# Performance work log

Hardware: AMD Instinct MI355X
Metric: run time of the kernel (lower is better)

The kernel has to match this reference:

```python
"""Hybrid decoder trunk: DEPTH post-norm (DeepNorm) layers, each made of a parallel-branch
token-mixer sub-layer followed by a conv-gated MLP sub-layer.

Token-mixer sub-layer (all branches read the same residual stream x, which is the
output of the previous LayerNorm):
  one combined input projection x @ w_in whose columns are partitioned into
    MoBA q/k/v (8 heads x 64), dilated-attention q/k/v (12 heads x 64 in 3 dilation
    groups), short-conv B / C / h (512 channels) and 3 per-channel gate logits (3 x D).
  A: MoBA block-sparse causal attention (block 256, top-3 past blocks + own block, gathered).
  B: short gated causal depthwise conv  y = B * conv3(C * h).
  C: LongNet dilated sliding-window attention, groups (128,1), (512,4), (2048,16),
     group outputs combined per position with weights proportional to their softmax
     denominators (softmax over the groups' log-sum-exp).
  Each branch is projected to D_MODEL, merged with sigmoid gates, then one output projection.
Channel mixer: SwiGLU MLP with a causal depthwise width-3 conv after the up-projection.
Residual: x <- LayerNorm(alpha * x + sublayer(x)), alpha = (2*DEPTH)^(1/4).
No positional encoding (NoPE).

Input  x: (BATCH, SEQ, D_MODEL) float32.  Output: (BATCH, SEQ, D_MODEL).
"""
import jax, jax.numpy as jnp
from jax import lax
import numpy as np

D_MODEL = 1024
BATCH = 2
SEQ = 8192
DEPTH = 2

HEAD_DIM = 64
MOBA_HEADS = 8
MOBA_BLOCK = 256
MOBA_TOPK = 3
MOBA_QCHUNK = 128
MOBA_W = MOBA_HEADS * HEAD_DIM
DIL_GROUPS = ((128, 1), (512, 4), (2048, 16))
DIL_HEADS_PER_GROUP = 4
DIL_HEADS = DIL_HEADS_PER_GROUP * len(DIL_GROUPS)
DIL_W = DIL_HEADS * HEAD_DIM
DIL_OUT_W = DIL_HEADS_PER_GROUP * HEAD_DIM
CONV_WIDTH = 512
CONV_K = 3
N_BRANCH = 3
SPLIT_SIZES = (MOBA_W, MOBA_W, MOBA_W, DIL_W, DIL_W, DIL_W,
               CONV_WIDTH, CONV_WIDTH, CONV_WIDTH, N_BRANCH * D_MODEL)
IN_COLS = sum(SPLIT_SIZES)
D_FF = 2816
FFN_CONV_K = 3
DN_ALPHA = (2 * DEPTH) ** 0.25
DN_BETA = (8 * DEPTH) ** -0.25
LN_EPS = 1e-5


def layer_norm(x, g, b):
    xf = x.astype(jnp.float32)
    mu = jnp.mean(xf, axis=-1, keepdims=True)
    var = jnp.mean(jnp.square(xf - mu), axis=-1, keepdims=True)
    return ((xf - mu) * lax.rsqrt(var + LN_EPS)).astype(x.dtype) * g + b


def causal_dwconv(u, w):
    """Causal depthwise conv over positions. u: (B,S,C), w: (K,C); y_t = sum_j w_j u_{t-j}."""
    k = w.shape[0]
    s = u.shape[1]
    up = jnp.pad(u, ((0, 0), (k - 1, 0), (0, 0)))
    y = up[:, k - 1:k - 1 + s] * w[0]
    for j in range(1, k):
        y = y + up[:, k - 1 - j:k - 1 - j + s] * w[j]
    return y


def moba_attention(q, k, v):
    """MoBA causal attention. q,k,v: (B,S,H,Dh) -> (B,S,H*Dh)."""
    b, s, h, dh = q.shape
    nb = -(-s // MOBA_BLOCK)
    sp = nb * MOBA_BLOCK
    pad = ((0, 0), (0, sp - s), (0, 0), (0, 0))
    q, k, v = (jnp.pad(t, pad).transpose(0, 2, 1, 3) for t in (q, k, v))
    kb = k.reshape(b, h, nb, MOBA_BLOCK, dh)
    vb = v.reshape(b, h, nb, MOBA_BLOCK, dh)
    scale = HEAD_DIM ** -0.5
    kmean = jnp.mean(kb, axis=3)
    gate = jnp.einsum('bhsd,bhnd->bhsn', q, kmean).astype(jnp.float32)
    q_blk = jnp.arange(sp) // MOBA_BLOCK
    past = jnp.arange(nb)[None, :] < q_blk[:, None]
    gate = jnp.where(past, gate, -jnp.inf)
    n_sel = max(1, min(MOBA_TOPK, nb - 1))
    _, sel = lax.top_k(gate, n_sel)
    sel_valid = sel < q_blk[:, None]

    nc = sp // MOBA_QCHUNK
    qc_len = MOBA_QCHUNK

    def to_chunks(t):
        t = t.reshape(b, h, nc, qc_len, *t.shape[3:])
        return jnp.moveaxis(t, 2, 0)

    bi = jnp.arange(b)[:, None, None, None]
    hi = jnp.arange(h)[None, :, None, None]
    n_g = n_sel * MOBA_BLOCK

    def chunk_attn(args):
        qc, selc, validc, c = args
        q_pos = c * qc_len + jnp.arange(qc_len)
        blk = (c * qc_len) // MOBA_BLOCK
        kg = kb[bi, hi, selc]
        vg = vb[bi, hi, selc]
        ko = lax.dynamic_index_in_dim(kb, blk, axis=2, keepdims=False)
        vo = lax.dynamic_index_in_dim(vb, blk, axis=2, keepdims=False)
        s_sel = jnp.einsum('bhqd,bhqknd->bhqkn', qc, kg).astype(jnp.float32) * scale
        s_sel = jnp.where(validc[..., None], s_sel, -jnp.inf).reshape(b, h, qc_len, n_g)
        s_own = jnp.einsum('bhqd,bhnd->bhqn', qc, ko).astype(jnp.float32) * scale
        k_pos = blk * MOBA_BLOCK + jnp.arange(MOBA_BLOCK)
        s_own = jnp.where(k_pos[None, :] <= q_pos[:, None], s_own, -jnp.inf)
        p = jax.nn.softmax(jnp.concatenate([s_sel, s_own], axis=-1), axis=-1).astype(v.dtype)
        p_sel = p[..., :n_g].reshape(b, h, qc_len, n_sel, MOBA_BLOCK)
        return (jnp.einsum('bhqkn,bhqknd->bhqd', p_sel, vg)
                + jnp.einsum('bhqn,bhnd->bhqd', p[..., n_g:], vo))

    out = lax.map(chunk_attn, (to_chunks(q), to_chunks(sel), to_chunks(sel_valid),
                               jnp.arange(nc)))
    out = jnp.moveaxis(out, 0, 2).reshape(b, h, sp, dh)[:, :, :s]
    return out.transpose(0, 2, 1, 3).reshape(b, s, h * dh)


def dilated_group_attention(q, k, v, window, dilation):
    """Causal dilated sliding window: query t attends t - m*dilation, m = 0..window/dilation.
    q,k,v: (B,S,Hg,Dh) -> out (B,S,Hg,Dh), lse (B,S,Hg)."""
    b, s, h, dh = q.shape
    span = window // dilation
    blk = span
    l = s // dilation
    nb = -(-l // blk)
    lp = nb * blk
    scale = HEAD_DIM ** -0.5

    def split(t):
        t = t.reshape(b, l, dilation, h, dh).transpose(0, 2, 3, 1, 4)
        return jnp.pad(t, ((0, 0), (0, 0), (0, 0), (0, lp - l), (0, 0)))

    def band(t):
        tb = t.reshape(b, dilation, h, nb, blk, dh)
        prev = jnp.pad(tb, ((0, 0), (0, 0), (0, 0), (1, 0), (0, 0), (0, 0)))[:, :, :, :-1]
        return jnp.concatenate([prev, tb], axis=4)

    qs, ks, vs = split(q), split(k), split(v)
    qb = qs.reshape(b, dilation, h, nb, blk, dh)
    kb, vb = band(ks), band(vs)
    sc = jnp.einsum('brhnqd,brhnkd->brhnqk', qb, kb).astype(jnp.float32) * scale
    q_pos = jnp.arange(nb)[:, None, None] * blk + jnp.arange(blk)[None, :, None]
    k_pos = jnp.arange(nb)[:, None, None] * blk - blk + jnp.arange(2 * blk)[None, None, :]
    dist = q_pos - k_pos
    mask = (dist >= 0) & (dist <= span) & (k_pos >= 0)
    sc = jnp.where(mask, sc, -jnp.inf)
    lse = jax.nn.logsumexp(sc, axis=-1)
    p = jnp.exp(sc - lse[..., None]).astype(v.dtype)
    o = jnp.einsum('brhnqk,brhnkd->brhnqd', p, vb)

    def merge(t):
        t = t.reshape(b, dilation, h, lp, *t.shape[5:])[:, :, :, :l]
        t = jnp.moveaxis(t, 3, 1)
        return t.reshape(b, s, h, *t.shape[4:])

    return merge(o), merge(lse)


def dilated_mixture(q, k, v):
    """q,k,v: (B,S,DIL_HEADS,Dh) -> (B,S,DIL_OUT_W); groups combined by softmax denominators."""
    b, s = q.shape[:2]
    outs, lses = [], []
    for g, (window, dilation) in enumerate(DIL_GROUPS):
        hs = slice(g * DIL_HEADS_PER_GROUP, (g + 1) * DIL_HEADS_PER_GROUP)
        o, lse = dilated_group_attention(q[:, :, hs], k[:, :, hs], v[:, :, hs], window, dilation)
        outs.append(o)
        lses.append(lse)
    wts = jax.nn.softmax(jnp.stack(lses, axis=0), axis=0).astype(q.dtype)
    out = jnp.einsum('gbsh,gbshd->bshd', wts, jnp.stack(outs, axis=0))
    return out.reshape(b, s, DIL_OUT_W)


def mixer_sublayer(x, w_in, w_short_conv, w_moba_proj, w_dil_proj, w_conv_proj, w_mix_out):
    b, s, _ = x.shape
    split_points = tuple(int(i) for i in np.cumsum(SPLIT_SIZES)[:-1])
    qa, ka, va, qd, kd, vd, b_gate, c_gate, hc, gate_logits = jnp.split(
        x @ w_in, split_points, axis=-1)
    heads = lambda t, n: t.reshape(b, s, n, HEAD_DIM)
    y_moba = moba_attention(heads(qa, MOBA_HEADS), heads(ka, MOBA_HEADS), heads(va, MOBA_HEADS))
    y_conv = b_gate * causal_dwconv(c_gate * hc, w_short_conv)
    y_dil = dilated_mixture(heads(qd, DIL_HEADS), heads(kd, DIL_HEADS), heads(vd, DIL_HEADS))
    gates = jax.nn.sigmoid(gate_logits).reshape(b, s, N_BRANCH, D_MODEL)
    merged = (gates[:, :, 0] * (y_moba @ w_moba_proj)
              + gates[:, :, 1] * (y_conv @ w_conv_proj)
              + gates[:, :, 2] * (y_dil @ w_dil_proj))
    return merged @ w_mix_out


def conv_ffn_sublayer(x, w_up, w_ffn_conv, b_ffn_conv, w_down):
    u = causal_dwconv(x @ w_up, w_ffn_conv) + b_ffn_conv
    gate, val = jnp.split(u, 2, axis=-1)
    return (jax.nn.silu(gate) * val) @ w_down


def setup_inputs(seed: int = 0) -> dict:
    key = jax.random.key(seed)
    ks = jax.random.split(key, 16)
    nrm = lambda k, shape, sc: jax.random.normal(k, shape, jnp.float32) * sc
    L = DEPTH
    return {
        "x": nrm(ks[0], (BATCH, SEQ, D_MODEL), 1.0),
        "w_in": nrm(ks[1], (L, D_MODEL, IN_COLS), D_MODEL ** -0.5),
        "w_short_conv": nrm(ks[2], (L, CONV_K, CONV_WIDTH), CONV_K ** -0.5),
        "w_moba_proj": nrm(ks[3], (L, MOBA_W, D_MODEL), MOBA_W ** -0.5),
        "w_dil_proj": nrm(ks[4], (L, DIL_OUT_W, D_MODEL), DIL_OUT_W ** -0.5),
        "w_conv_proj": nrm(ks[5], (L, CONV_WIDTH, D_MODEL), CONV_WIDTH ** -0.5),
        "w_mix_out": nrm(ks[6], (L, D_MODEL, D_MODEL), DN_BETA * D_MODEL ** -0.5),
        "ln1_g": 1.0 + nrm(ks[7], (L, D_MODEL), 0.02),
        "ln1_b": nrm(ks[8], (L, D_MODEL), 0.02),
        "w_up": nrm(ks[9], (L, D_MODEL, 2 * D_FF), D_MODEL ** -0.5),
        "w_ffn_conv": nrm(ks[10], (L, FFN_CONV_K, 2 * D_FF), FFN_CONV_K ** -0.5),
        "b_ffn_conv": nrm(ks[11], (L, 2 * D_FF), 0.02),
        "w_down": nrm(ks[12], (L, D_FF, D_MODEL), DN_BETA * D_FF ** -0.5),
        "ln2_g": 1.0 + nrm(ks[13], (L, D_MODEL), 0.02),
        "ln2_b": nrm(ks[14], (L, D_MODEL), 0.02),
    }


def reference(x, w_in, w_short_conv, w_moba_proj, w_dil_proj, w_conv_proj, w_mix_out,
              ln1_g, ln1_b, w_up, w_ffn_conv, b_ffn_conv, w_down, ln2_g, ln2_b):
    for l in range(DEPTH):
        mix = mixer_sublayer(x, w_in[l], w_short_conv[l], w_moba_proj[l], w_dil_proj[l],
                             w_conv_proj[l], w_mix_out[l])
        x = layer_norm(DN_ALPHA * x + mix, ln1_g[l], ln1_b[l])
        ffn = conv_ffn_sublayer(x, w_up[l], w_ffn_conv[l], b_ffn_conv[l], w_down[l])
        x = layer_norm(DN_ALPHA * x + ffn, ln2_g[l], ln2_b[l])
    return x
```

## Files before the change

kernel.hip:

```cpp
#include <hip/hip_runtime.h>
#include <hip/hip_cooperative_groups.h>
#include <cstdio>
#include <cstdint>
namespace cg = cooperative_groups;

#define LAS __attribute__((address_space(3)))
#define GAS __attribute__((address_space(1)))
typedef unsigned short bf16_t;
typedef short bf16x8 __attribute__((ext_vector_type(8)));
typedef short s16x4 __attribute__((ext_vector_type(4)));
typedef float f32x4 __attribute__((ext_vector_type(4)));
typedef float f32x16 __attribute__((ext_vector_type(16)));
typedef unsigned u32x4 __attribute__((ext_vector_type(4)));
typedef unsigned u32x2 __attribute__((ext_vector_type(2)));
typedef float f32x2_t __attribute__((ext_vector_type(2)));
typedef __bf16 bf16x2_t __attribute__((ext_vector_type(2)));

constexpr int M_TOK = 16384, SEQ = 8192, DM = 1024, INC = 8448, DFF = 2816, DFF2 = 5632;
constexpr float LN_EPS = 1e-5f;
constexpr float DN_ALPHA = 1.41421356237f;
constexpr int NPH_LAYER = 14, NPH = 2 * NPH_LAYER;

constexpr size_t MiB = 1u << 20;
constexpr size_t W_IN = 1 * MiB;
constexpr size_t W_MOBA = W_IN + (size_t)INC * DM * 2;
constexpr size_t W_CONV = W_MOBA + 1024 * 512 * 2;
constexpr size_t W_DIL = W_CONV + 1024 * 512 * 2;
constexpr size_t W_MIX = W_DIL + 1024 * 256 * 2;
constexpr size_t W_UP = W_MIX + 1024 * 1024 * 2;
constexpr size_t W_DOWN = W_UP + (size_t)DFF2 * DM * 2;
constexpr size_t W_END = W_DOWN + (size_t)DM * DFF * 2;
constexpr size_t WS_XB = W_END;
constexpr size_t WS_KMEAN = WS_XB + 32 * MiB;
constexpr size_t WS_LSE = WS_KMEAN + 131072;
constexpr size_t WS_BIG = WS_KMEAN + 1 * MiB;
constexpr size_t B_QA = WS_BIG, B_BC = B_QA + 16 * MiB, B_QD = B_BC + 16 * MiB, B_YD = B_QD + 24 * MiB, B_KA = B_YD + 8 * MiB,
                 B_VTA = B_KA + 16 * MiB, B_KD = B_VTA + 16 * MiB, B_VTD = B_KD + 24 * MiB, B_CC = B_VTD + 24 * MiB, B_HH = B_CC + 16 * MiB,
                 B_END = B_HH + 16 * MiB;
constexpr size_t B_G = B_KA;
constexpr size_t B_U = WS_BIG;
constexpr size_t B_H = WS_BIG + 88 * MiB;
constexpr size_t WS_NEED = B_END;
static_assert(W_END % 256 == 0 && B_G + 96 * MiB <= B_HH && B_H + 88 * MiB <= B_END, "ws map");

// ... 92 lines not shown
            for (int b = 0; b < 2; ++b)
#pragma unroll
                for (int m = 0; m < 4; ++m)
#pragma unroll
                    for (int n = 0; n < 2; ++n) acc[a][b][m][n] = (f32x4){0.f, 0.f, 0.f, 0.f};
        cur = nxt; cA = nA; cB = nB; vBc[0] = vBn[0]; vBc[1] = vBn[1]; hBc = hBn; ++ui;
        if (wr == 1) PG8_BAR;
    }
    PG8_WAIT_V(0);
    PG8_BAR;
#undef PG8_SA
#undef PG8_SB
#undef PG8_STAGE
#undef PG8_LDA
#undef PG8_LDB
#undef PG8_MMA
#undef PG8_WAIT_V
#undef PG8_WAIT_L
#undef PG8_BAR
#undef PG8_SCHED
}

template <int ACT> struct EpiBf16 {
    __device__ __forceinline__ void operator()(const f32x4 (&acc)[2][2][4][2], const GUnit& u, int wr, int wc, int fr, int fq) const {
#pragma unroll
        for (int ai = 0; ai < 2; ++ai)
#pragma unroll
            for (int m = 0; m < 4; ++m) {
                const int row = u.r0 + ai * HALF + wr * 64 + m * 16 + fr;
                bf16_t* rowp = u.O + (size_t)row * u.ldc + u.c0 + wc * 32 + 8 * fq;
#pragma unroll
                for (int bj = 0; bj < 2; ++bj) {
                    f32x4 v0 = acc[ai][bj][m][0], v1 = acc[ai][bj][m][1];
                    if (ACT == 1) {
#pragma unroll
                        for (int k = 0; k < 4; ++k) { v0[k] = fast_sigmoid(v0[k]); v1[k] = fast_sigmoid(v1[k]); }
                    }
                    u32x4 w; w.x = cvtpk(v0[0], v0[1]); w.y = cvtpk(v0[2], v0[3]); w.z = cvtpk(v1[0], v1[1]); w.w = cvtpk(v1[2], v1[3]);
                    *(u32x4*)(rowp + bj * HALF) = w;
                }
            }
    }
};
template <bool FIRST> struct EpiMerge {
    const bf16_t* G; bf16_t* Mg; int gi;
    __device__ __forceinline__ void operator()(const f32x4 (&acc)[2][2][4][2], const GUnit& u, int wr, int wc, int fr, int fq) const {
#pragma unroll
        for (int ai = 0; ai < 2; ++ai)
#pragma unroll
            for (int m = 0; m < 4; ++m) {
                const int row = u.r0 + ai * HALF + wr * 64 + m * 16 + fr;
#pragma unroll
                for (int bj = 0; bj < 2; ++bj) {
                    const int col = u.c0 + bj * HALF + wc * 32 + 8 * fq;
                    const u32x4 g = *(const u32x4*)(G + (size_t)row * 3072 + gi * 1024 + col);
                    bf16_t* mp = Mg + (size_t)row * 1024 + col;
                    u32x4 o = (u32x4){0u, 0u, 0u, 0u};
                    if (!FIRST) o = *(const u32x4*)mp;
                    const f32x4 v0 = acc[ai][bj][m][0], v1 = acc[ai][bj][m][1];
                    u32x4 w;
                    w.x = cvtpk(bflo(g.x) * v0[0] + bflo(o.x), bfhi(g.x) * v0[1] + bfhi(o.x));
                    w.y = cvtpk(bflo(g.y) * v0[2] + bflo(o.y), bfhi(g.y) * v0[3] + bfhi(o.y));
                    w.z = cvtpk(bflo(g.z) * v1[0] + bflo(o.z), bfhi(g.z) * v1[1] + bfhi(o.z));
                    w.w = cvtpk(bflo(g.w) * v1[2] + bflo(o.w), bfhi(g.w) * v1[3] + bfhi(o.w));
                    *(u32x4*)mp = w;
                }
            }
    }
};
struct EpiRes {
    const float* base; float* out;
    __device__ __forceinline__ void operator()(const f32x4 (&acc)[2][2][4][2], const GUnit& u, int wr, int wc, int fr, int fq) const {
#pragma unroll
        for (int ai = 0; ai < 2; ++ai)
#pragma unroll
            for (int m = 0; m < 4; ++m) {
                const int row = u.r0 + ai * HALF + wr * 64 + m * 16 + fr;
#pragma unroll
                for (int bj = 0; bj < 2; ++bj) {
                    const size_t off = (size_t)row * 1024 + u.c0 + bj * HALF + wc * 32 + 8 * fq;
                    const f32x4 b0 = *(const f32x4*)(base + off), b1 = *(const f32x4*)(base + off + 4);
                    *(f32x4*)(out + off) = b0 * DN_ALPHA + acc[ai][bj][m][0];
                    *(f32x4*)(out + off + 4) = b1 * DN_ALPHA + acc[ai][bj][m][1];
                }
            }
    }
};

struct SchedSimple {
    int nM, nN, G, c; const char* A; size_t a_tile; const char* B; size_t b_tile; unsigned ldb; bf16_t* O; int ldc;
    __device__ __forceinline__ bool next(int i, GUnit& u) const {
        const long L = (long)i * G + c; if (L >= (long)nM * nN) return false;
        int pm, pn; tile_order((int)L, nM, nN, pm, pn);
        u.A = A + (size_t)pm * a_tile; u.B = B + (size_t)pn * b_tile; u.ldb = ldb; u.O = O; u.ldc = ldc; u.r0 = pm * 256; u.c0 = pn * 256; return true;
    }
// ... 6 lines not shown
            int pm, pn; tile_order((int)L, 64, 16, pm, pn);
            const int wtile = pn < 4 ? pn : (pn < 10 ? pn + 2 : pn + 5);
            u.A = xb + (size_t)pm * 256 * 2048; u.B = wt + (size_t)wtile * 256 * 2048; u.ldb = 2048; u.r0 = pm * 256;
            size_t sec; int ct, ldc = 512;
            if (wtile < 2) { sec = B_QA; ct = wtile; }
            else if (wtile < 4) { sec = B_KA; ct = wtile - 2; }
            else if (wtile < 9) { sec = B_QD; ct = wtile - 6; ldc = 768; }
            else if (wtile < 12) { sec = B_KD; ct = wtile - 9; ldc = 768; }
            else if (wtile < 17) { sec = B_BC; ct = wtile - 15; }
            else if (wtile < 19) { sec = B_CC; ct = wtile - 17; }
            else { sec = B_HH; ct = wtile - 19; }
            u.O = (bf16_t*)(ws + sec); u.ldc = ldc; u.c0 = ct * 256;
        } else {
            const int v = (int)L - 1024, sub = v >> 6, it = v & 63;
            u.ldc = 16384; u.c0 = it * 256;
            if (sub < 2) {
                u.A = wt + (size_t)(1024 + 256 * sub) * 2048; u.B = xb + (size_t)it * 256 * 2048; u.ldb = 2048; u.O = (bf16_t*)(ws + B_VTA); u.r0 = 256 * sub;
            } else {
                const int g = sub - 2, r = 1 << (2 * g), b = it >> 5, idx = it & 31, per = 32 >> (2 * g), rho = idx / per, p0 = (idx % per) * 256;
                u.A = wt + (size_t)(3072 + 256 * g) * 2048; u.B = xb + (size_t)(b * SEQ + p0 * r + rho) * 2048; u.ldb = 2048u * (unsigned)r;
                u.O = (bf16_t*)(ws + B_VTD); u.r0 = 256 * g;
            }
        }
        return true;
    }
};
}

__device__ __forceinline__ int crow(int r, int hi) { return (r & 3) + 8 * (r >> 2) + 4 * hi; }
struct AttnSt { f32x16 o0, o1; float m, l; };
struct Frags { bf16x8 k[4]; s16x4 v0[4]; s16x4 v1[4]; };

__device__ __forceinline__ void load_frags(Frags& f, const bf16_t* kp, const bf16_t* v0p, const bf16_t* v1p) {
#pragma unroll
    for (int d0 = 0; d0 < 4; ++d0) f.k[d0] = *(const bf16x8*)(kp + 16 * d0);
#pragma unroll
    for (int j = 0; j < 4; ++j) { f.v0[j] = *(const s16x4*)(v0p + 8 * j); f.v1[j] = *(const s16x4*)(v1p + 8 * j); }
}
#define CAT8(a, b) (bf16x8){a[0], a[1], a[2], a[3], b[0], b[1], b[2], b[3]}
__device__ __forceinline__ void attn_step(AttnSt& st, const bf16x8 (&qf)[4], const Frags& f, int kvbase, int hi, int lo_b, int hi_b) {
    f32x16 p;
#pragma unroll
    for (int r = 0; r < 16; ++r) p[r] = 0.f;
#pragma unroll
    for (int d0 = 0; d0 < 4; ++d0) p = __builtin_amdgcn_mfma_f32_32x32x16_bf16(f.k[d0], qf[d0], p, 0, 0, 0);
    const float C2 = 0.125f * 1.44269504089f;
// ... 229 lines not shown
    bf16x8 qf[4];
#pragma unroll
    for (int d0 = 0; d0 < 4; ++d0) qf[d0] = *(const bf16x8*)(Qrow + 16 * d0 + 8 * hi);
    AttnSt st; attn_init(st);
    int s = (p0 >= 128) ? 0 : ((128 - p0) >> 5);
    Frags f, fn;
    { const int kv = p0 - 128 + 32 * s; load_frags(f, Kl + (size_t)((kv + l31) * r) * 768, V0 + kv, V1 + kv); }
    for (;;) {
        const bool has = (s + 1) < 5;
        if (has) { const int kv = p0 - 128 + 32 * (s + 1); load_frags(fn, Kl + (size_t)((kv + l31) * r) * 768, V0 + kv, V1 + kv); }
        attn_step(st, qf, f, p0 - 128 + 32 * s, hi, p - 128, p);
        if (!has) break;
        f = fn; ++s;
    }
    const float lt = attn_store(st, Qrow, hi, dry);
    if (hi == 0 && !dry) ((float*)(ws + WS_LSE))[(size_t)(b * SEQ + tok) * 12 + hd] = 0.69314718056f * (st.m + __builtin_amdgcn_logf(lt));
}

__device__ __forceinline__ float wave_sum(float v) {
#pragma unroll
    for (int o = 1; o < 64; o <<= 1) v += __shfl_xor(v, o);
    return v;
}
__device__ __forceinline__ void transpose_item(const float* W, int K, int N, bf16_t* WT, LAS float* scr, int item, int lane) {
    const int nblk = N / 32, kb = item / nblk, nb = item % nblk, k0 = 64 * kb, n0 = 32 * nb;
#pragma unroll 8
    for (int i = 0; i < 32; ++i) { const int kk = 2 * i + (lane >> 5); scr[kk * 33 + (lane & 31)] = W[(size_t)(k0 + kk) * N + n0 + (lane & 31)]; }
    asm volatile("s_waitcnt lgkmcnt(0)" ::: "memory");
    const int c = lane & 7;
#pragma unroll
    for (int j = 0; j < 4; ++j) { const int n = (lane >> 3) + 8 * j; const LAS float* s = scr + (8 * c) * 33 + n;
        u32x4 o; o.x = cvtpk(s[0 * 33], s[1 * 33]); o.y = cvtpk(s[2 * 33], s[3 * 33]); o.z = cvtpk(s[4 * 33], s[5 * 33]); o.w = cvtpk(s[6 * 33], s[7 * 33]);
        *(u32x4*)(WT + (size_t)(n0 + n) * K + k0 + 8 * c) = o; }
    asm volatile("s_waitcnt lgkmcnt(0)" ::: "memory");
}

#define XB_TMO      128
#define XB_XCNT(j)  (256  + 64 * (j))
#define XB_XSUB(j)  (1280 + 64 * (j))
#define XB_XGEN(j)  (2304 + 64 * (j))
#define XB_TOP      3328
#define XB_TOPGEN   3392
#define XCD_BAR_WORDS 3456
#define XB_SPIN_CAP (1u << 22)
__device__ __forceinline__ unsigned xb_ld(unsigned* p)              { return __hip_atomic_load(p, __ATOMIC_RELAXED, __HIP_MEMORY_SCOPE_AGENT); }
__device__ __forceinline__ unsigned xb_add(unsigned* p, unsigned v) { return __hip_atomic_fetch_add(p, v, __ATOMIC_RELAXED, __HIP_MEMORY_SCOPE_AGENT); }
__device__ __forceinline__ unsigned xb_xcc_id() { return (unsigned)__builtin_amdgcn_s_getreg((3 << 11) | 20) & 0xFu; }
#define XB_SPIN(cond, bar) do { unsigned _sp = 0; while (cond) { __builtin_amdgcn_s_sleep(1); \
    if ((++_sp & 255u) == 0u) { if (xb_ld(&(bar)[XB_TMO])) break; if (_sp > XB_SPIN_CAP) { atomicAdd(&(bar)[XB_TMO], 1u); break; } } } } while (0)
struct XcdBarrier { unsigned* bar; unsigned x; volatile LAS unsigned* st; };
__device__ __forceinline__ XcdBarrier xcd_barrier_post(unsigned* bar, volatile LAS unsigned* st) {
    XcdBarrier b; b.bar = bar; b.x = xb_xcc_id(); b.st = st;
    if (threadIdx.x == 0) (void)xb_add(&bar[XB_XCNT(b.x)], 1u);
    return b;
}
__device__ __forceinline__ void xcd_barrier_complete(unsigned* bar, unsigned x, unsigned& nloc, unsigned& nx) {
// ... 28 lines not shown
            else XB_SPIN(xb_ld(&bar[XB_TOPGEN]) == tg, bar);
            __builtin_amdgcn_fence(__ATOMIC_ACQUIRE, "agent");
            xb_add(&bar[XB_XGEN(b.x)], 1u);
            asm volatile("s_waitcnt vmcnt(0)" ::: "memory");
        } else {
            XB_SPIN(xb_ld(&bar[XB_XGEN(b.x)]) == gen, bar);
            __builtin_amdgcn_fence(__ATOMIC_ACQUIRE, "agent");
            asm volatile("s_waitcnt vmcnt(0)" ::: "memory");
        }
    }
    __syncthreads();
}

struct Params { const float* in[15]; float* out; unsigned char* ws; int ph_lo, ph_hi; };

__global__ void __launch_bounds__(512, 2) mega_fwd(Params P) {
    extern __shared__ __attribute__((aligned(16))) unsigned char lds_raw[];
    LAS unsigned char* lds = (LAS unsigned char*)lds_raw;
    cg::grid_group grid = cg::this_grid();
    volatile LAS unsigned* MISC = (volatile LAS unsigned*)(lds + 131072);
    if (threadIdx.x < 64) MISC[threadIdx.x] = 0u;
    __syncthreads();
    XcdBarrier xbar = xcd_barrier_post((unsigned*)((GAS unsigned char*)P.ws), MISC + 8);
    for (int ph = P.ph_lo; ph < P.ph_hi; ++ph) {
        int tid = threadIdx.x; asm volatile("" : "+v"(tid));
        size_t zoff = 0; asm volatile("" : "+s"(zoff));
        unsigned char* ws = (unsigned char*)((GAS unsigned char*)P.ws + zoff);
        float* outp = (float*)((GAS float*)P.out + zoff);
#define INP(i) ((const float*)((const GAS float*)P.in[i] + zoff))
        int G = gridDim.x, wg = blockIdx.x; asm volatile("" : "+s"(G), "+s"(wg));
        const int lane = tid & 63, wave = __builtin_amdgcn_readfirstlane(tid >> 6);
        const int gw = wg * 8 + wave, NGW = G * 8;
        const int gt = wg * 512 + tid, NGT = G * 512;
        bf16_t* XB = (bf16_t*)(ws + WS_XB);
        const int l = ph / NPH_LAYER, k = ph % NPH_LAYER;
        const float* xres = (l == 0) ? INP(0) : outp;
#ifdef ONLY
        if (k != ONLY) continue;
#endif
#ifdef SKIPK
        if (k == SKIPK) continue;
#endif
#ifdef SKIPK2
        if (k == SKIPK2) continue;
#endif
        switch (k) {
        case 0: {
            LAS float* scr = (LAS float*)(lds + wave * 16384);
            const int I0 = 16 * 264, I1 = 8 * 32, I2 = 8 * 32, I3 = 4 * 32, I4 = 16 * 32, I5 = 16 * 176, I6 = 44 * 32;
            const int NIT = I0 + I1 + I2 + I3 + I4 + I5 + I6;
            for (int it = gw; it < NIT; it += NGW) {
                int r = it;
                if (r < I0) { transpose_item(INP(1) + (size_t)l * DM * INC, DM, INC, (bf16_t*)(ws + W_IN), scr, r, lane); continue; } r -= I0;
                if (r < I1) { transpose_item(INP(3) + (size_t)l * 512 * DM, 512, DM, (bf16_t*)(ws + W_MOBA), scr, r, lane); continue; } r -= I1;
                if (r < I2) { transpose_item(INP(5) + (size_t)l * 512 * DM, 512, DM, (bf16_t*)(ws + W_CONV), scr, r, lane); continue; } r -= I2;
                if (r < I3) { transpose_item(INP(4) + (size_t)l * 256 * DM, 256, DM, (bf16_t*)(ws + W_DIL), scr, r, lane); continue; } r -= I3;
                if (r < I4) { transpose_item(INP(6) + (size_t)l * DM * DM, DM, DM, (bf16_t*)(ws + W_MIX), scr, r, lane); continue; } r -= I4;
                if (r < I5) { transpose_item(INP(9) + (size_t)l * DM * DFF2, DM, DFF2, (bf16_t*)(ws + W_UP), scr, r, lane); continue; } r -= I5;
                transpose_item(INP(12) + (size_t)l * DFF * DM, DFF, DM, (bf16_t*)(ws + W_DOWN), scr, r, lane);
            }
            if (l == 0) {
                const float* x = INP(0);
                for (int it = gt; it < M_TOK * DM / 8; it += NGT) {
                    const f32x4 a = *(const f32x4*)(x + (size_t)it * 8), c = *(const f32x4*)(x + (size_t)it * 8 + 4);
                    u32x4 o; o.x = cvtpk(a[0], a[1]); o.y = cvtpk(a[2], a[3]); o.z = cvtpk(c[0], c[1]); o.w = cvtpk(c[2], c[3]);
                    *(u32x4*)(XB + (size_t)it * 8) = o;
                }
            }
        } break;
        case 1: {
            pg8::SchedIN S{G, wg, (const char*)XB, (const char*)(ws + W_IN), ws};
            pg8::EpiBf16<0> E;
            pg8::gemm_phase(lds, tid, DM, 2048u, S, E);
        } break;
        case 2: {
            {
                LAS float* red = (LAS float*)lds;
                const bf16_t* KA = (const bf16_t*)(ws + B_KA);
                for (int it = wg; it < 256; it += G) {
                    const int b = it >> 7, j = (it >> 2) & 31, cgp = it & 3;
                    const int col = cgp * 128 + (tid & 127), rp = tid >> 7;
                    const bf16_t* src = KA + (size_t)(b * SEQ + j * 256 + rp * 64) * 512 + col;
                    float s = 0.f;
                    for (int rr = 0; rr < 64; ++rr) s += __uint_as_float((unsigned)src[(size_t)rr * 512] << 16);
                    __syncthreads();
                    red[tid] = s;
                    __syncthreads();
                    if (tid < 128) {
                        const float tot = (red[tid] + red[tid + 128]) + (red[tid + 256] + red[tid + 384]);
                        const int hh = col >> 6, d = col & 63;
                        ((float*)(ws + WS_KMEAN))[(size_t)((b * 8 + hh) * 32 + j) * 64 + d] = tot * (1.0f / 256.0f);
                    }
                }
            }
            {
                bf16_t* BC = (bf16_t*)(ws + B_BC); const bf16_t* CCp = (const bf16_t*)(ws + B_CC); const bf16_t* HHp = (const bf16_t*)(ws + B_HH);
                const float* wsc = INP(2) + (size_t)l * 3 * 512;
                for (int it = gt; it < M_TOK * 64; it += NGT) {
                    const int row = it >> 6, c8 = (it & 63) * 8, tpos = row & (SEQ - 1);
                    float accv[8];
#pragma unroll
                    for (int e = 0; e < 8; ++e) accv[e] = 0.f;
#pragma unroll
                    for (int j = 0; j < 3; ++j) {
                        if (tpos >= j) {
                            const u32x4 cv = *(const u32x4*)(CCp + (size_t)(row - j) * 512 + c8), hv = *(const u32x4*)(HHp + (size_t)(row - j) * 512 + c8);
                            const f32x4 w0 = *(const f32x4*)(wsc + j * 512 + c8), w1 = *(const f32x4*)(wsc + j * 512 + c8 + 4);
                            accv[0] += w0[0] * bflo(cv.x) * bflo(hv.x); accv[1] += w0[1] * bfhi(cv.x) * bfhi(hv.x);
                            accv[2] += w0[2] * bflo(cv.y) * bflo(hv.y); accv[3] += w0[3] * bfhi(cv.y) * bfhi(hv.y);
                            accv[4] += w1[0] * bflo(cv.z) * bflo(hv.z); accv[5] += w1[1] * bfhi(cv.z) * bfhi(hv.z);
                            accv[6] += w1[2] * bflo(cv.w) * bflo(hv.w); accv[7] += w1[3] * bfhi(cv.w) * bfhi(hv.w);
                        }
                    }
                    const u32x4 bv = *(const u32x4*)(BC + (size_t)row * 512 + c8);
                    u32x4 o;
                    o.x = cvtpk(bflo(bv.x) * accv[0], bfhi(bv.x) * accv[1]); o.y = cvtpk(bflo(bv.y) * accv[2], bfhi(bv.y) * accv[3]);
                    o.z = cvtpk(bflo(bv.z) * accv[4], bfhi(bv.z) * accv[5]); o.w = cvtpk(bflo(bv.w) * accv[6], bfhi(bv.w) * accv[7]);
                    *(u32x4*)(BC + (size_t)row * 512 + c8) = o;
                }
            }
        } break;
        case 3: {
            const int vcu = (G % 8 == 0) ? (wg % 8) * (G / 8) + wg / 8 : wg;
            for (int uidx = vcu; uidx < 256; uidx += G) {
                const int bh = uidx >> 4, s = uidx & 15;
                moba_unit(ws, lds, MISC, bh >> 3, bh & 7, s, wave, lane, tid);
                moba_unit(ws, lds, MISC, bh >> 3, bh & 7, 31 - s, wave, lane, tid);
            }
            { const int per = (6144 + NGW - 1) / NGW, t0 = (vcu * 8 + wave) * per;
              for (int t = t0; t < t0 + per && t < 6144; ++t) dil_tile(ws, t, lane); }
        } break;
        case 4: {
            {
                const bf16_t* QD = (const bf16_t*)(ws + B_QD); const float* LSE = (const float*)(ws + WS_LSE); bf16_t* YD = (bf16_t*)(ws + B_YD);
                for (int it = gt; it < M_TOK * 32; it += NGT) {
                    const int row = it >> 5, hh = (it >> 3) & 3, d8 = (it & 7) * 8;
                    const float l0 = LSE[(size_t)row * 12 + hh], l1 = LSE[(size_t)row * 12 + 4 + hh], l2 = LSE[(size_t)row * 12 + 8 + hh];
                    const float mx = fmaxf(l0, fmaxf(l1, l2));
                    float e0 = __expf(l0 - mx), e1 = __expf(l1 - mx), e2 = __expf(l2 - mx);
                    const float inv = 1.0f / (e0 + e1 + e2); e0 *= inv; e1 *= inv; e2 *= inv;
                    const u32x4 a = *(const u32x4*)(QD + (size_t)row * 768 + hh * 64 + d8), bq = *(const u32x4*)(QD + (size_t)row * 768 + 256 + hh * 64 + d8),
                                c = *(const u32x4*)(QD + (size_t)row * 768 + 512 + hh * 64 + d8);
                    u32x4 o;
                    o.x = cvtpk(e0 * bflo(a.x) + e1 * bflo(bq.x) + e2 * bflo(c.x), e0 * bfhi(a.x) + e1 * bfhi(bq.x) + e2 * bfhi(c.x));
                    o.y = cvtpk(e0 * bflo(a.y) + e1 * bflo(bq.y) + e2 * bflo(c.y), e0 * bfhi(a.y) + e1 * bfhi(bq.y) + e2 * bfhi(c.y));
                    o.z = cvtpk(e0 * bflo(a.z) + e1 * bflo(bq.z) + e2 * bflo(c.z), e0 * bfhi(a.z) + e1 * bfhi(bq.z) + e2 * bfhi(c.z));
                    o.w = cvtpk(e0 * bflo(a.w) + e1 * bflo(bq.w) + e2 * bflo(c.w), e0 * bfhi(a.w) + e1 * bfhi(bq.w) + e2 * bfhi(c.w));
                    *(u32x4*)(YD + (size_t)row * 256 + hh * 64 + d8) = o;
                }
            }
            pg8::SchedSimple S{64, 12, G, wg, (const char*)XB, (size_t)256 * 2048, (const char*)(ws + W_IN) + (size_t)5376 * 2048, (size_t)256 * 2048, 2048u, (bf16_t*)(ws + B_G), 3072};
            pg8::EpiBf16<1> E;
            pg8::gemm_phase(lds, tid, DM, 2048u, S, E);
        } break;
        case 5: {
            bf16_t* MG = XB;
            { pg8::SchedSimple S{64, 4, G, wg, (const char*)(ws + B_QA), (size_t)256 * 1024, (const char*)(ws + W_MOBA), (size_t)256 * 1024, 1024u, MG, 1024};
              pg8::EpiMerge<true> E{(const bf16_t*)(ws + B_G), MG, 0}; pg8::gemm_phase(lds, tid, 512, 1024u, S, E); }
            { pg8::SchedSimple S{64, 4, G, wg, (const char*)(ws + B_BC), (size_t)256 * 1024, (const char*)(ws + W_CONV), (size_t)256 * 1024, 1024u, MG, 1024};
              pg8::EpiMerge<false> E{(const bf16_t*)(ws + B_G), MG, 1}; pg8::gemm_phase(lds, tid, 512, 1024u, S, E); }
            { pg8::SchedSimple S{64, 4, G, wg, (const char*)(ws + B_YD), (size_t)256 * 512, (const char*)(ws + W_DIL), (size_t)256 * 512, 512u, MG, 1024};
              pg8::EpiMerge<false> E{(const bf16_t*)(ws + B_G), MG, 2}; pg8::gemm_phase(lds, tid, 256, 512u, S, E); }
        } break;
        case 6: {
            pg8::SchedSimple S{64, 4, G, wg, (const char*)XB, (size_t)256 * 2048, (const char*)(ws + W_MIX), (size_t)256 * 2048, 2048u, nullptr, 0};
            pg8::EpiRes E{xres, outp};
            pg8::gemm_phase(lds, tid, DM, 2048u, S, E);
        } break;
        case 7: case 13: {
            const float* gam = INP(k == 7 ? 7 : 13) + (size_t)l * DM; const float* bet = INP(k == 7 ? 8 : 14) + (size_t)l * DM;
            for (int m = gw; m < M_TOK; m += NGW) {
                f32x4* xr = (f32x4*)(outp + (size_t)m * DM) + lane;
                f32x4 v[4]; float s = 0.f;
#pragma unroll
                for (int j = 0; j < 4; ++j) { v[j] = xr[64 * j]; s += (v[j][0] + v[j][1]) + (v[j][2] + v[j][3]); }
                const float mean = wave_sum(s) * (1.f / DM); float s2 = 0.f;
#pragma unroll
                for (int j = 0; j < 4; ++j) { v[j] = v[j] - mean; s2 += (v[j][0] * v[j][0] + v[j][1] * v[j][1]) + (v[j][2] * v[j][2] + v[j][3] * v[j][3]); }
                const float rstd = 1.f / sqrtf(wave_sum(s2) * (1.f / DM) + LN_EPS);
                u32x2* o8 = (u32x2*)(XB + (size_t)m * DM) + lane;
#pragma unroll
                for (int j = 0; j < 4; ++j) {
                    const f32x4 gg = *((const f32x4*)gam + lane + 64 * j), bb = *((const f32x4*)bet + lane + 64 * j);
                    const f32x4 y = v[j] * rstd * gg + bb;
                    xr[64 * j] = y;
                    u32x2 o; o.x = cvtpk(y[0], y[1]); o.y = cvtpk(y[2], y[3]); o8[64 * j] = o;
                }
            }
        } break;
        case 8: case 10: {
            const int bb = (k == 10);
            pg8::SchedSimple S{32, 22, G, wg, (const char*)XB + (size_t)bb * SEQ * 2048, (size_t)256 * 2048, (const char*)(ws + W_UP), (size_t)256 * 2048, 2048u, (bf16_t*)(ws + B_U), DFF2};
            pg8::EpiBf16<0> E;
            pg8::gemm_phase(lds, tid, DM, 2048u, S, E);
        } break;
        case 9: case 11: {
            const int bb = (k == 11);
            const bf16_t* U = (const bf16_t*)(ws + B_U); bf16_t* Hh = (bf16_t*)(ws + B_H) + (size_t)bb * SEQ * DFF;
            const float* wf = INP(10) + (size_t)l * 3 * DFF2; const float* bfc = INP(11) + (size_t)l * DFF2;
            for (int it = gt; it < SEQ * 352; it += NGT) {
                const int t = it / 352, c8 = (it % 352) * 8;
                float ga[8], va[8];
                { const f32x4 b0 = *(const f32x4*)(bfc + c8), b1 = *(const f32x4*)(bfc + c8 + 4), d0 = *(const f32x4*)(bfc + DFF + c8), d1 = *(const f32x4*)(bfc + DFF + c8 + 4);
#pragma unroll
                  for (int e = 0; e < 4; ++e) { ga[e] = b0[e]; ga[4 + e] = b1[e]; va[e] = d0[e]; va[4 + e] = d1[e]; } }
#pragma unroll
                for (int j = 0; j < 3; ++j) {
                    if (t >= j) {
                        const u32x4 ug = *(const u32x4*)(U + (size_t)(t - j) * DFF2 + c8), uv = *(const u32x4*)(U + (size_t)(t - j) * DFF2 + DFF + c8);
                        const f32x4 w0 = *(const f32x4*)(wf + j * DFF2 + c8), w1 = *(const f32x4*)(wf + j * DFF2 + c8 + 4);
                        const f32x4 x0 = *(const f32x4*)(wf + j * DFF2 + DFF + c8), x1 = *(const f32x4*)(wf + j * DFF2 + DFF + c8 + 4);
                        ga[0] += w0[0] * bflo(ug.x); ga[1] += w0[1] * bfhi(ug.x); ga[2] += w0[2] * bflo(ug.y); ga[3] += w0[3] * bfhi(ug.y);
                        ga[4] += w1[0] * bflo(ug.z); ga[5] += w1[1] * bfhi(ug.z); ga[6] += w1[2] * bflo(ug.w); ga[7] += w1[3] * bfhi(ug.w);
                        va[0] += x0[0] * bflo(uv.x); va[1] += x0[1] * bfhi(uv.x); va[2] += x0[2] * bflo(uv.y); va[3] += x0[3] * bfhi(uv.y);
                        va[4] += x1[0] * bflo(uv.z); va[5] += x1[1] * bfhi(uv.z); va[6] += x1[2] * bflo(uv.w); va[7] += x1[3] * bfhi(uv.w);
                    }
                }
                float hv[8];
#pragma unroll
                for (int e = 0; e < 8; ++e) hv[e] = ga[e] * fast_sigmoid(ga[e]) * va[e];
                u32x4 o; o.x = cvtpk(hv[0], hv[1]); o.y = cvtpk(hv[2], hv[3]); o.z = cvtpk(hv[4], hv[5]); o.w = cvtpk(hv[6], hv[7]);
                *(u32x4*)(Hh + (size_t)t * DFF + c8) = o;
            }
        } break;
        case 12: {
            pg8::SchedSimple S{64, 4, G, wg, (const char*)(ws + B_H), (size_t)256 * DFF * 2, (const char*)(ws + W_DOWN), (size_t)256 * DFF * 2, (unsigned)(DFF * 2), nullptr, 0};
            pg8::EpiRes E{outp, outp};
            pg8::gemm_phase(lds, tid, DFF, (unsigned)(DFF * 2), S, E);
        } break;
        default: break;
        }
        if (ph + 1 < P.ph_hi) {
            if (ph == P.ph_lo) grid.sync();
            else xcd_barrier(xbar);
#ifdef PROBE_SYNC
            for (int rep = 0; rep < PROBE_SYNC; ++rep) xcd_barrier(xbar);
#endif
        }
    }
}

constexpr int LDS_BYTES = 131072 + 1024;

extern "C" void kernel_launch(void* const* d_in, const int* in_sizes, int n_in, void* d_out, int out_size, void* d_ws, size_t ws_size, hipStream_t stream) {
    static int grid = 0;
    if (grid == 0) {
        if (n_in != 15 || out_size != M_TOK * DM || ws_size < WS_NEED) { fprintf(stderr, "kernel_launch: unexpected shapes (n_in %d out %d ws %zu need %zu)\n", n_in, out_size, ws_size, (size_t)WS_NEED); grid = -1; return; }
        int dev = 0, cus = 0, per_cu = 0;
        hipGetDevice(&dev);
        hipDeviceGetAttribute(&cus, hipDeviceAttributeMultiprocessorCount, dev);
        hipFuncSetAttribute((const void*)mega_fwd, hipFuncAttributeMaxDynamicSharedMemorySize, LDS_BYTES);
        hipOccupancyMaxActiveBlocksPerMultiprocessor(&per_cu, (const void*)mega_fwd, 512, LDS_BYTES);
        if (per_cu < 1) { fprintf(stderr, "kernel_launch: occupancy query says %d blocks/CU\n", per_cu); per_cu = 1; }
        grid = cus;
        (void)hipGetLastError();
    }
    if (grid < 0) return;
    if (hipMemsetAsync(d_ws, 0, 16384, stream) != hipSuccess) { fprintf(stderr, "kernel_launch: memset failed\n"); return; }
    Params p{};
    for (int i = 0; i < 15; ++i) p.in[i] = (const float*)d_in[i];
    p.out = (float*)d_out; p.ws = (unsigned char*)d_ws;
#ifndef MK_SPLIT
    p.ph_lo = 0; p.ph_hi = NPH;
    void* args[] = {&p};
    hipError_t e = hipLaunchCooperativeKernel((const void*)mega_fwd, dim3(grid), dim3(512), args, LDS_BYTES, stream);
// ... 11 lines not shown
```

Baseline: 2.599 ms.

## Fuse FFN causal conv and SwiGLU into the up-projection GEMM epilogue

The up-projection GEMM now uses overlapping 254-row tiles with a 2-row halo, and its epilogue applies the causal depthwise conv, bias and SwiGLU directly. It writes H instead of materializing U, which removes the separate conv/SwiGLU phases and cuts three phases per layer. To put the gate and value columns of each 128-column chunk in the same tile, the W_up transpose permutes its columns. The cost is a small amount of redundant GEMM work on the halo rows and extra LDS for boundary exchange, plus compile-time dry-run probe hooks.

Result: faster. 2.393 ms (-8.0%).

```diff
diff --git a/kernel.hip b/kernel.hip
--- a/kernel.hip
+++ b/kernel.hip
@@ -19,7 +19,7 @@
 constexpr int M_TOK = 16384, SEQ = 8192, DM = 1024, INC = 8448, DFF = 2816, DFF2 = 5632;
 constexpr float LN_EPS = 1e-5f;
 constexpr float DN_ALPHA = 1.41421356237f;
-constexpr int NPH_LAYER = 14, NPH = 2 * NPH_LAYER;
+constexpr int NPH_LAYER = 11, NPH = 2 * NPH_LAYER;
 
 constexpr size_t MiB = 1u << 20;
 constexpr size_t W_IN = 1 * MiB;
@@ -158,7 +158,9 @@
 }
 
 template <int ACT> struct EpiBf16 {
+    bool dry;
     __device__ __forceinline__ void operator()(const f32x4 (&acc)[2][2][4][2], const GUnit& u, int wr, int wc, int fr, int fq) const {
+        if (dry) return;
 #pragma unroll
         for (int ai = 0; ai < 2; ++ai)
 #pragma unroll
@@ -179,8 +181,9 @@
     }
 };
 template <bool FIRST> struct EpiMerge {
-    const bf16_t* G; bf16_t* Mg; int gi;
+    const bf16_t* G; bf16_t* Mg; int gi; bool dry;
     __device__ __forceinline__ void operator()(const f32x4 (&acc)[2][2][4][2], const GUnit& u, int wr, int wc, int fr, int fq) const {
+        if (dry) return;
 #pragma unroll
         for (int ai = 0; ai < 2; ++ai)
 #pragma unroll
@@ -205,8 +208,9 @@
     }
 };
 struct EpiRes {
-    const float* base; float* out;
+    const float* base; float* out; bool dry;
     __device__ __forceinline__ void operator()(const f32x4 (&acc)[2][2][4][2], const GUnit& u, int wr, int wc, int fr, int fq) const {
+        if (dry) return;
 #pragma unroll
         for (int ai = 0; ai < 2; ++ai)
 #pragma unroll
@@ -259,6 +263,87 @@
                 u.O = (bf16_t*)(ws + B_VTD); u.r0 = 256 * g;
             }
         }
+        return true;
+    }
+};
+
+struct EpiFfn {
+    const float* wf; const float* bfc; bf16_t* H; LAS float* bnd; bool dry;
+    __device__ __forceinline__ void operator()(const f32x4 (&acc)[2][2][4][2], const GUnit& u, int wr, int wc, int fr, int fq) const {
+        if (dry) return;
+        const int lane = fq * 16 + fr;
+        const int it = u.ldc;
+        const int tmax = SEQ - 254 * it;
+        const bool zero_halo = (it == 0) && (wr == 0);
+        const int colloc = wc * 32 + 8 * fq;
+        if (fr >= 14) {
+#pragma unroll
+            for (int ai = 0; ai < 2; ++ai)
+#pragma unroll
+                for (int bj = 0; bj < 2; ++bj)
+#pragma unroll
+                    for (int n = 0; n < 2; ++n)
+                        *(LAS f32x4*)(bnd + ((ai * 2 + wr) * 2 + (fr - 14)) * 256 + bj * 128 + colloc + 4 * n) = acc[ai][bj][3][n];
+        }
+        asm volatile("s_waitcnt lgkmcnt(0)" ::: "memory");
+        __builtin_amdgcn_s_barrier();
+        asm volatile("" ::: "memory");
+        const int src1 = (lane & 48) | ((fr + 15) & 15), src2 = (lane & 48) | ((fr + 14) & 15);
+#pragma unroll
+        for (int n = 0; n < 2; ++n) {
+            const int gcol = u.c0 + colloc + 4 * n;
+            f32x4 w[2][3], bb[2];
+#pragma unroll
+            for (int bj = 0; bj < 2; ++bj) {
+#pragma unroll
+                for (int j = 0; j < 3; ++j) w[bj][j] = *(const f32x4*)(wf + j * DFF2 + bj * DFF + gcol);
+                bb[bj] = *(const f32x4*)(bfc + bj * DFF + gcol);
+            }
+#pragma unroll
+            for (int ai = 0; ai < 2; ++ai) {
+                const int gidx = ai * 2 + wr;
+                f32x4 pr1[2], pr2[2];
+#pragma unroll
+                for (int bj = 0; bj < 2; ++bj) {
+                    if (gidx > 0) {
+                        pr1[bj] = *(const LAS f32x4*)(bnd + ((gidx - 1) * 2 + 1) * 256 + bj * 128 + colloc + 4 * n);
+                        pr2[bj] = *(const LAS f32x4*)(bnd + ((gidx - 1) * 2 + (fr & 1)) * 256 + bj * 128 + colloc + 4 * n);
+                    } else { pr1[bj] = (f32x4){0.f, 0.f, 0.f, 0.f}; pr2[bj] = (f32x4){0.f, 0.f, 0.f, 0.f}; }
+                }
+#pragma unroll
+                for (int m = 0; m < 4; ++m) {
+                    f32x4 o[2];
+#pragma unroll
+                    for (int bj = 0; bj < 2; ++bj) {
+                        f32x4 cur = acc[ai][bj][m][n];
+                        if (ai == 0 && m == 0) { if (zero_halo && fr < 2) cur = (f32x4){0.f, 0.f, 0.f, 0.f}; }
+                        f32x4 c1, c2;
+#pragma unroll
+                        for (int e = 0; e < 4; ++e) { c1[e] = __shfl(cur[e], src1); c2[e] = __shfl(cur[e], src2); }
+                        const f32x4 p1 = (fr >= 1) ? c1 : pr1[bj], p2 = (fr >= 2) ? c2 : pr2[bj];
+                        o[bj] = w[bj][0] * cur + w[bj][1] * p1 + w[bj][2] * p2 + bb[bj];
+                        pr1[bj] = c1; pr2[bj] = c2;
+                    }
+                    const int rl = ai * HALF + wr * 64 + m * 16 + fr;
+                    if (rl >= 2 && (rl - 2) < tmax) {
+                        float hv[4];
+#pragma unroll
+                        for (int e = 0; e < 4; ++e) hv[e] = o[0][e] * fast_sigmoid(o[0][e]) * o[1][e];
+                        u32x2 pk; pk.x = cvtpk(hv[0], hv[1]); pk.y = cvtpk(hv[2], hv[3]);
+                        *(u32x2*)(H + (size_t)(u.r0 + rl - 2) * DFF + gcol) = pk;
+                    }
+                }
+            }
+        }
+    }
+};
+struct SchedFfn {
+    int G, c; const char* xb; const char* wt;
+    __device__ __forceinline__ bool next(int i, GUnit& u) const {
+        const long L = (long)i * G + c; if (L >= 66 * 22) return false;
+        int pm, pn; tile_order((int)L, 66, 22, pm, pn);
+        const int b = pm / 33, it = pm % 33;
+        u.A = xb + ((long)(b * SEQ + 254 * it) - 2) * 2048; u.B = wt + (size_t)pn * 256 * 2048; u.ldb = 2048; u.O = nullptr; u.ldc = it; u.r0 = b * SEQ + 254 * it; u.c0 = pn * 128;
         return true;
     }
 };
@@ -534,6 +619,7 @@
     for (int o = 1; o < 64; o <<= 1) v += __shfl_xor(v, o);
     return v;
 }
+template <bool PERM_UP = false>
 __device__ __forceinline__ void transpose_item(const float* W, int K, int N, bf16_t* WT, LAS float* scr, int item, int lane) {
     const int nblk = N / 32, kb = item / nblk, nb = item % nblk, k0 = 64 * kb, n0 = 32 * nb;
 #pragma unroll 8
@@ -543,7 +629,8 @@
 #pragma unroll
     for (int j = 0; j < 4; ++j) { const int n = (lane >> 3) + 8 * j; const LAS float* s = scr + (8 * c) * 33 + n;
         u32x4 o; o.x = cvtpk(s[0 * 33], s[1 * 33]); o.y = cvtpk(s[2 * 33], s[3 * 33]); o.z = cvtpk(s[4 * 33], s[5 * 33]); o.w = cvtpk(s[6 * 33], s[7 * 33]);
-        *(u32x4*)(WT + (size_t)(n0 + n) * K + k0 + 8 * c) = o; }
+        int nr = n0 + n; if (PERM_UP) { const int hv = nr >= DFF ? 1 : 0, nn = nr - hv * DFF; nr = (nn >> 7) * 256 + hv * 128 + (nn & 127); }
+        *(u32x4*)(WT + (size_t)nr * K + k0 + 8 * c) = o; }
     asm volatile("s_waitcnt lgkmcnt(0)" ::: "memory");
 }
 
@@ -618,7 +705,13 @@
     if (threadIdx.x < 64) MISC[threadIdx.x] = 0u;
     __syncthreads();
     XcdBarrier xbar = xcd_barrier_post((unsigned*)((GAS unsigned char*)P.ws), MISC + 8);
+#if defined(PROBE_GEMM) || defined(PROBE_EW)
+    for (int it = 2 * P.ph_lo; it < 2 * P.ph_hi; ++it) {
+        const int ph = it >> 1; int dflag = ((it & 1) == 0); asm volatile("" : "+s"(dflag));
+#else
     for (int ph = P.ph_lo; ph < P.ph_hi; ++ph) {
+        const int dflag = 0;
+#endif
         int tid = threadIdx.x; asm volatile("" : "+v"(tid));
         size_t zoff = 0; asm volatile("" : "+s"(zoff));
         unsigned char* ws = (unsigned char*)((GAS unsigned char*)P.ws + zoff);
@@ -640,6 +733,18 @@
 #ifdef SKIPK2
         if (k == SKIPK2) continue;
 #endif
+        {
+#ifdef PROBE_GEMM
+        const bool gdry = dflag != 0;
+#else
+        const bool gdry = false;
+#endif
+#ifdef PROBE_EW
+        const bool edry = dflag != 0;
+#else
+        const bool edry = false;
+#endif
+        if (dflag && !(gdry && (k == 1 || k == 4 || k == 5 || k == 6 || k == 8 || k == 9)) && !(edry && (k == 0 || k == 2 || k == 4 || k == 7 || k == 10))) continue;
         switch (k) {
         case 0: {
             LAS float* scr = (LAS float*)(lds + wave * 16384);
@@ -652,7 +757,7 @@
                 if (r < I2) { transpose_item(INP(5) + (size_t)l * 512 * DM, 512, DM, (bf16_t*)(ws + W_CONV), scr, r, lane); continue; } r -= I2;
                 if (r < I3) { transpose_item(INP(4) + (size_t)l * 256 * DM, 256, DM, (bf16_t*)(ws + W_DIL), scr, r, lane); continue; } r -= I3;
                 if (r < I4) { transpose_item(INP(6) + (size_t)l * DM * DM, DM, DM, (bf16_t*)(ws + W_MIX), scr, r, lane); continue; } r -= I4;
-                if (r < I5) { transpose_item(INP(9) + (size_t)l * DM * DFF2, DM, DFF2, (bf16_t*)(ws + W_UP), scr, r, lane); continue; } r -= I5;
+                if (r < I5) { transpose_item<true>(INP(9) + (size_t)l * DM * DFF2, DM, DFF2, (bf16_t*)(ws + W_UP), scr, r, lane); continue; } r -= I5;
                 transpose_item(INP(12) + (size_t)l * DFF * DM, DFF, DM, (bf16_t*)(ws + W_DOWN), scr, r, lane);
             }
             if (l == 0) {
@@ -666,7 +771,7 @@
         } break;
         case 1: {
             pg8::SchedIN S{G, wg, (const char*)XB, (const char*)(ws + W_IN), ws};
-            pg8::EpiBf16<0> E;
+            pg8::EpiBf16<0> E{gdry};
             pg8::gemm_phase(lds, tid, DM, 2048u, S, E);
         } break;
         case 2: {
@@ -712,7 +817,7 @@
                     u32x4 o;
                     o.x = cvtpk(bflo(bv.x) * accv[0], bfhi(bv.x) * accv[1]); o.y = cvtpk(bflo(bv.y) * accv[2], bfhi(bv.y) * accv[3]);
                     o.z = cvtpk(bflo(bv.z) * accv[4], bfhi(bv.z) * accv[5]); o.w = cvtpk(bflo(bv.w) * accv[6], bfhi(bv.w) * accv[7]);
-                    *(u32x4*)(BC + (size_t)row * 512 + c8) = o;
+                    if (!edry || accv[0] == 1.2345e33f) *(u32x4*)(BC + (size_t)row * 512 + c8) = o;
                 }
             }
         } break;
@@ -727,7 +832,7 @@
               for (int t = t0; t < t0 + per && t < 6144; ++t) dil_tile(ws, t, lane); }
         } break;
         case 4: {
-            {
+            if (!(dflag && !edry)) {
                 const bf16_t* QD = (const bf16_t*)(ws + B_QD); const float* LSE = (const float*)(ws + WS_LSE); bf16_t* YD = (bf16_t*)(ws + B_YD);
                 for (int it = gt; it < M_TOK * 32; it += NGT) {
                     const int row = it >> 5, hh = (it >> 3) & 3, d8 = (it & 7) * 8;
@@ -746,24 +851,24 @@
                 }
             }
             pg8::SchedSimple S{64, 12, G, wg, (const char*)XB, (size_t)256 * 2048, (const char*)(ws + W_IN) + (size_t)5376 * 2048, (size_t)256 * 2048, 2048u, (bf16_t*)(ws + B_G), 3072};
-            pg8::EpiBf16<1> E;
-            pg8::gemm_phase(lds, tid, DM, 2048u, S, E);
+            pg8::EpiBf16<1> E{gdry};
+            if (!(dflag && !gdry)) pg8::gemm_phase(lds, tid, DM, 2048u, S, E);
         } break;
         case 5: {
             bf16_t* MG = XB;
             { pg8::SchedSimple S{64, 4, G, wg, (const char*)(ws + B_QA), (size_t)256 * 1024, (const char*)(ws + W_MOBA), (size_t)256 * 1024, 1024u, MG, 1024};
-              pg8::EpiMerge<true> E{(const bf16_t*)(ws + B_G), MG, 0}; pg8::gemm_phase(lds, tid, 512, 1024u, S, E); }
+              pg8::EpiMerge<true> E{(const bf16_t*)(ws + B_G), MG, 0, gdry}; pg8::gemm_phase(lds, tid, 512, 1024u, S, E); }
             { pg8::SchedSimple S{64, 4, G, wg, (const char*)(ws + B_BC), (size_t)256 * 1024, (const char*)(ws + W_CONV), (size_t)256 * 1024, 1024u, MG, 1024};
-              pg8::EpiMerge<false> E{(const bf16_t*)(ws + B_G), MG, 1}; pg8::gemm_phase(lds, tid, 512, 1024u, S, E); }
+              pg8::EpiMerge<false> E{(const bf16_t*)(ws + B_G), MG, 1, gdry}; pg8::gemm_phase(lds, tid, 512, 1024u, S, E); }
             { pg8::SchedSimple S{64, 4, G, wg, (const char*)(ws + B_YD), (size_t)256 * 512, (const char*)(ws + W_DIL), (size_t)256 * 512, 512u, MG, 1024};
-              pg8::EpiMerge<false> E{(const bf16_t*)(ws + B_G), MG, 2}; pg8::gemm_phase(lds, tid, 256, 512u, S, E); }
+              pg8::EpiMerge<false> E{(const bf16_t*)(ws + B_G), MG, 2, gdry}; pg8::gemm_phase(lds, tid, 256, 512u, S, E); }
         } break;
         case 6: {
             pg8::SchedSimple S{64, 4, G, wg, (const char*)XB, (size_t)256 * 2048, (const char*)(ws + W_MIX), (size_t)256 * 2048, 2048u, nullptr, 0};
-            pg8::EpiRes E{xres, outp};
+            pg8::EpiRes E{xres, outp, gdry};
             pg8::gemm_phase(lds, tid, DM, 2048u, S, E);
         } break;
-        case 7: case 13: {
+        case 7: case 10: {
             const float* gam = INP(k == 7 ? 7 : 13) + (size_t)l * DM; const float* bet = INP(k == 7 ? 8 : 14) + (size_t)l * DM;
             for (int m = gw; m < M_TOK; m += NGW) {
                 f32x4* xr = (f32x4*)(outp + (size_t)m * DM) + lane;
@@ -779,52 +884,23 @@
                 for (int j = 0; j < 4; ++j) {
                     const f32x4 gg = *((const f32x4*)gam + lane + 64 * j), bb = *((const f32x4*)bet + lane + 64 * j);
                     const f32x4 y = v[j] * rstd * gg + bb;
-                    xr[64 * j] = y;
-                    u32x2 o; o.x = cvtpk(y[0], y[1]); o.y = cvtpk(y[2], y[3]); o8[64 * j] = o;
+                    if (!edry || y[0] == 1.2345e33f) { xr[64 * j] = y;
+                    u32x2 o; o.x = cvtpk(y[0], y[1]); o.y = cvtpk(y[2], y[3]); o8[64 * j] = o; }
                 }
             }
         } break;
-        case 8: case 10: {
-            const int bb = (k == 10);
-            pg8::SchedSimple S{32, 22, G, wg, (const char*)XB + (size_t)bb * SEQ * 2048, (size_t)256 * 2048, (const char*)(ws + W_UP), (size_t)256 * 2048, 2048u, (bf16_t*)(ws + B_U), DFF2};
-            pg8::EpiBf16<0> E;
+        case 8: {
+            pg8::SchedFfn S{G, wg, (const char*)XB, (const char*)(ws + W_UP)};
+            pg8::EpiFfn E{INP(10) + (size_t)l * 3 * DFF2, INP(11) + (size_t)l * DFF2, (bf16_t*)(ws + B_H), (LAS float*)(lds + 131072 + 1024), gdry};
             pg8::gemm_phase(lds, tid, DM, 2048u, S, E);
         } break;
-        case 9: case 11: {
-            const int bb = (k == 11);
-            const bf16_t* U = (const bf16_t*)(ws + B_U); bf16_t* Hh = (bf16_t*)(ws + B_H) + (size_t)bb * SEQ * DFF;
-            const float* wf = INP(10) + (size_t)l * 3 * DFF2; const float* bfc = INP(11) + (size_t)l * DFF2;
-            for (int it = gt; it < SEQ * 352; it += NGT) {
-                const int t = it / 352, c8 = (it % 352) * 8;
-                float ga[8], va[8];
-                { const f32x4 b0 = *(const f32x4*)(bfc + c8), b1 = *(const f32x4*)(bfc + c8 + 4), d0 = *(const f32x4*)(bfc + DFF + c8), d1 = *(const f32x4*)(bfc + DFF + c8 + 4);
-#pragma unroll
-                  for (int e = 0; e < 4; ++e) { ga[e] = b0[e]; ga[4 + e] = b1[e]; va[e] = d0[e]; va[4 + e] = d1[e]; } }
-#pragma unroll
-                for (int j = 0; j < 3; ++j) {
-                    if (t >= j) {
-                        const u32x4 ug = *(const u32x4*)(U + (size_t)(t - j) * DFF2 + c8), uv = *(const u32x4*)(U + (size_t)(t - j) * DFF2 + DFF + c8);
-                        const f32x4 w0 = *(const f32x4*)(wf + j * DFF2 + c8), w1 = *(const f32x4*)(wf + j * DFF2 + c8 + 4);
-                        const f32x4 x0 = *(const f32x4*)(wf + j * DFF2 + DFF + c8), x1 = *(const f32x4*)(wf + j * DFF2 + DFF + c8 + 4);
-                        ga[0] += w0[0] * bflo(ug.x); ga[1] += w0[1] * bfhi(ug.x); ga[2] += w0[2] * bflo(ug.y); ga[3] += w0[3] * bfhi(ug.y);
-                        ga[4] += w1[0] * bflo(ug.z); ga[5] += w1[1] * bfhi(ug.z); ga[6] += w1[2] * bflo(ug.w); ga[7] += w1[3] * bfhi(ug.w);
-                        va[0] += x0[0] * bflo(uv.x); va[1] += x0[1] * bfhi(uv.x); va[2] += x0[2] * bflo(uv.y); va[3] += x0[3] * bfhi(uv.y);
-                        va[4] += x1[0] * bflo(uv.z); va[5] += x1[1] * bfhi(uv.z); va[6] += x1[2] * bflo(uv.w); va[7] += x1[3] * bfhi(uv.w);
-                    }
-                }
-                float hv[8];
-#pragma unroll
-                for (int e = 0; e < 8; ++e) hv[e] = ga[e] * fast_sigmoid(ga[e]) * va[e];
-                u32x4 o; o.x = cvtpk(hv[0], hv[1]); o.y = cvtpk(hv[2], hv[3]); o.z = cvtpk(hv[4], hv[5]); o.w = cvtpk(hv[6], hv[7]);
-                *(u32x4*)(Hh + (size_t)t * DFF + c8) = o;
-            }
-        } break;
-        case 12: {
+        case 9: {
             pg8::SchedSimple S{64, 4, G, wg, (const char*)(ws + B_H), (size_t)256 * DFF * 2, (const char*)(ws + W_DOWN), (size_t)256 * DFF * 2, (unsigned)(DFF * 2), nullptr, 0};
-            pg8::EpiRes E{outp, outp};
+            pg8::EpiRes E{outp, outp, gdry};
             pg8::gemm_phase(lds, tid, DFF, (unsigned)(DFF * 2), S, E);
         } break;
         default: break;
+        }
         }
         if (ph + 1 < P.ph_hi) {
             if (ph == P.ph_lo) grid.sync();
@@ -836,7 +912,7 @@
     }
 }
 
-constexpr int LDS_BYTES = 131072 + 1024;
+constexpr int LDS_BYTES = 131072 + 1024 + 8192;
 
 extern "C" void kernel_launch(void* const* d_in, const int* in_sizes, int n_in, void* d_out, int out_size, void* d_ws, size_t ws_size, hipStream_t stream) {
     static int grid = 0;
```
